# Kernel tuning notes

Measured on AMD Instinct MI355X. Metric: run time of the kernel, lower is better.

The kernel has to match this reference:

```python
import math
import jax, jax.numpy as jnp
from jax import lax
import numpy as np

D_MODEL = 1024
BATCH = 16
SEQ = 2048
DEPTH = 1
DEC_BATCH = 128
DEC_SEQ = 8
PAST_LEN = 8192
PAGE_SIZE = 128

N_MEM = 256
GLA_HEADS = 4
GLA_DV = D_MODEL // (2 * GLA_HEADS)
GLA_DK = GLA_DV // 2
GLA_GATE_RANK = 16
GLA_TAU = 16.0
GLA_CHUNK = 64
MLA_HEADS = 8
MLA_V = D_MODEL // (2 * MLA_HEADS)
MLA_NOPE = MLA_V
MLA_ROPE = MLA_V // 2
MLA_Q_RANK = 3 * D_MODEL // 8
MLA_KV_RANK = D_MODEL // 4
ROPE_THETA = 10000.0
Q_BLOCK = 128
X_HEADS = 4
X_DIM = D_MODEL // 8
D_FF = 4 * D_MODEL
EPS = 1e-6

GLA_WIDTH = GLA_HEADS * GLA_DV
MLA_WIDTH = MLA_HEADS * MLA_V
MIX_WIDTH = GLA_WIDTH + MLA_WIDTH
IN_SIZES = (GLA_HEADS * GLA_DK, GLA_HEADS * GLA_DK, GLA_WIDTH, GLA_WIDTH, GLA_GATE_RANK,
            MLA_Q_RANK, MLA_KV_RANK, MLA_ROPE)
SPLIT_POINTS = tuple(int(v) for v in np.cumsum(IN_SIZES)[:-1])
D_IN = sum(IN_SIZES)
MLA_SCALE = (MLA_NOPE + MLA_ROPE) ** -0.5


def rms_norm(x, g):
    xf = x.astype(jnp.float32)
    y = xf * lax.rsqrt(jnp.mean(xf * xf, axis=-1, keepdims=True) + EPS)
    return (y * g.astype(jnp.float32)).astype(x.dtype)


def rope(x, pos):
    half = x.shape[-1] // 2
    inv = ROPE_THETA ** (-jnp.arange(half, dtype=jnp.float32) / half)
    ang = pos.astype(jnp.float32)[:, None] * inv[None, :]
    cos = jnp.cos(ang)[None, :, None, :]
    sin = jnp.sin(ang)[None, :, None, :]
    xf = x.astype(jnp.float32)
    x1, x2 = xf[..., :half], xf[..., half:]
    return jnp.concatenate([x1 * cos - x2 * sin, x2 * cos + x1 * sin], axis=-1).astype(x.dtype)


def gla_recurrence(q, k, v, log_a, s0):
    B, T = q.shape[:2]
    c = math.gcd(T, GLA_CHUNK)
    n = T // c

    def to_chunks(t):
        return jnp.moveaxis(t.reshape(B, n, c, *t.shape[2:]), 1, 0).astype(jnp.float32)

    qc, kc, vc, ac = to_chunks(q), to_chunks(k), to_chunks(v), to_chunks(log_a)
    causal = jnp.tril(jnp.ones((c, c), dtype=bool))[None, :, :, None, None]

    def step(s, inp):
        qi, ki, vi, ai = inp
        b = jnp.cumsum(ai, axis=1)
        o_inter = jnp.einsum('bthk,bhkv->bthv', qi * jnp.exp(b), s)
        diff = jnp.where(causal, b[:, :, None] - b[:, None, :], -jnp.inf)
        att = jnp.einsum('bthk,bshk,btshk->bhts', qi, ki, jnp.exp(diff))
        o_intra = jnp.einsum('bhts,bshv->bthv', att, vi)
        b_last = b[:, -1]
        s_new = s * jnp.exp(b_last)[..., None] + jnp.einsum(
            'bshk,bshv->bhkv', ki * jnp.exp(b_last[:, None] - b), vi)
        return s_new, o_inter + o_intra

    s_fin, o = lax.scan(step, s0.astype(jnp.float32), (qc, kc, vc, ac))
    o = jnp.moveaxis(o, 0, 1).reshape(B, T, GLA_HEADS, GLA_DV)
    return o, s_fin


def mix_inputs(h, pos, lp):
    B, T, _ = h.shape
    z = h @ lp['w_in']
    q, k, v, r, a, qa, kva, kpe = jnp.split(z, SPLIT_POINTS, axis=-1)
    q = q.reshape(B, T, GLA_HEADS, GLA_DK) * (GLA_DK ** -0.5)
    k = k.reshape(B, T, GLA_HEADS, GLA_DK)
    v = v.reshape(B, T, GLA_HEADS, GLA_DV)
    gate_pre = (a @ lp['w_gla_a2'] + lp['b_gla_a']).astype(jnp.float32)
    log_a = (jax.nn.log_sigmoid(gate_pre) / GLA_TAU).reshape(B, T, GLA_HEADS, GLA_DK)
    qf = (rms_norm(qa, lp['g_mla_qa']) @ lp['w_mla_qb']).reshape(B, T, MLA_HEADS, MLA_NOPE + MLA_ROPE)
    qn = rms_norm(qf[..., :MLA_NOPE], lp['g_q_nope'])
    qp = rope(rms_norm(qf[..., MLA_NOPE:], lp['g_q_rope']), pos)
    ckv = rms_norm(kva, lp['g_mla_kva'])
    kp = rope(rms_norm(kpe, lp['g_k_rope'])[:, :, None, :], pos)[:, :, 0]
    return (q, k, v, r, log_a), (qn, qp, ckv, kp)


def mla_decompress(ckv, lp):
    B, S, _ = ckv.shape
    kv = (ckv @ lp['w_mla_kvb']).reshape(B, S, MLA_HEADS, MLA_NOPE + MLA_V)
    kn = rms_norm(kv[..., :MLA_NOPE], lp['g_k_nope'])
    return kn, kv[..., MLA_NOPE:]


def mla_scores(qn, qp, kn, kp):
    s = jnp.einsum('bthd,bshd->bhts', qn, kn) + jnp.einsum('bthd,bsd->bhts', qp, kp)
    return s.astype(jnp.float32) * MLA_SCALE


def mla_prompt_attention(qn, qp, kn, kp, v):
    B, T = qn.shape[:2]
    qb = math.gcd(T, Q_BLOCK)
    nb = T // qb
    qn_b = qn.reshape(B, nb, qb, MLA_HEADS, MLA_NOPE).swapaxes(0, 1)
    qp_b = qp.reshape(B, nb, qb, MLA_HEADS, MLA_ROPE).swapaxes(0, 1)
    kpos = jnp.arange(T)

    def block(args):
        i, qn_i, qp_i = args
        s = mla_scores(qn_i, qp_i, kn, kp)
        qpos = i * qb + jnp.arange(qb)
        s = jnp.where(kpos[None, :] <= qpos[:, None], s, -jnp.inf)
        p = jax.nn.softmax(s, axis=-1).astype(v.dtype)
        return jnp.einsum('bhts,bshd->bthd', p, v)

    o = lax.map(block, (jnp.arange(nb), qn_b, qp_b))
    return o.swapaxes(0, 1).reshape(B, T, MLA_HEADS, MLA_V)


def online_update(carry, s, v):
    m, l, acc = carry
    m_new = jnp.maximum(m, jnp.max(s, axis=-1))
    corr = jnp.exp(m - m_new)
    p = jnp.exp(s - m_new[..., None])
    l = l * corr + jnp.sum(p, axis=-1)
    acc = acc * corr[..., None] + jnp.einsum('bhts,bshd->bhtd', p, v.astype(jnp.float32))
    return (m_new, l, acc)


def mla_sample_attention(qn, qp, ckv_new, kp_new, pool_ckv, pool_kpe, page_table, lp):
    B, T = qn.shape[:2]
    carry = (jnp.full((B, MLA_HEADS, T), -jnp.inf, jnp.float32),
             jnp.zeros((B, MLA_HEADS, T), jnp.float32),
             jnp.zeros((B, MLA_HEADS, T, MLA_V), jnp.float32))

    def page_step(c, pages):
        ckv = pool_ckv[pages]
        kp = pool_kpe[pages]
        kn, v = mla_decompress(ckv, lp)
        return online_update(c, mla_scores(qn, qp, kn, kp), v), None

    carry, _ = lax.scan(page_step, carry, page_table.T)
    kn, v = mla_decompress(ckv_new, lp)
    s = mla_scores(qn, qp, kn, kp_new)
    s = jnp.where(jnp.tril(jnp.ones((T, T), dtype=bool)), s, -jnp.inf)
    m, l, acc = online_update(carry, s, v)
    o = acc / l[..., None]
    return o.transpose(0, 2, 1, 3).astype(qn.dtype)


def mix_output(o_gla, r, o_mla, lp):
    B, T = r.shape[:2]
    og = rms_norm(o_gla.astype(r.dtype), lp['g_gla_o']).reshape(B, T, GLA_WIDTH) * jax.nn.silu(r)
    om = o_mla.reshape(B, T, MLA_WIDTH)
    return jnp.concatenate([og, om], axis=-1) @ lp['w_out']


def memory_kv(mem, lp):
    B, N, _ = mem.shape
    m = rms_norm(mem, lp['g_mem'])
    k = rms_norm((m @ lp['w_xk']).reshape(B, N, X_HEADS, X_DIM), lp['g_xk'])
    v = (m @ lp['w_xv']).reshape(B, N, X_HEADS, X_DIM)
    return k, v


def cross_attend(h, mk, mv, lp):
    B, T, _ = h.shape
    q = rms_norm((h @ lp['w_xq']).reshape(B, T, X_HEADS, X_DIM), lp['g_xq'])
    s = jnp.einsum('bthd,bnhd->bhtn', q, mk).astype(jnp.float32) * (X_DIM ** -0.5)
    p = jax.nn.softmax(s, axis=-1).astype(mv.dtype)
    o = jnp.einsum('bhtn,bnhd->bthd', p, mv).reshape(B, T, X_HEADS * X_DIM)
    return o @ lp['w_xo']


def ffn(h, lp):
    u = jnp.maximum(h @ lp['w_ff1'], 0)
    return (u * u) @ lp['w_ff2']


def prompt_layer(x, mem, lp):
    B, T, _ = x.shape
    pos = jnp.arange(T)
    h = rms_norm(x, lp['g_mix'])
    (q, k, v, r, log_a), (qn, qp, ckv, kp) = mix_inputs(h, pos, lp)
    s0 = jnp.zeros((B, GLA_HEADS, GLA_DK, GLA_DV), jnp.float32)
    o_gla, s_gla = gla_recurrence(q, k, v, log_a, s0)
    kn, vm = mla_decompress(ckv, lp)
    o_mla = mla_prompt_attention(qn, qp, kn, kp, vm)
    x = x + mix_output(o_gla, r, o_mla, lp)
    mk, mv = memory_kv(mem, lp)
    x = x + cross_attend(rms_norm(x, lp['g_x']), mk, mv, lp)
    x = x + ffn(rms_norm(x, lp['g_ff']), lp)
    return x, ckv, kp, mk, mv, s_gla.astype(x.dtype)


def sample_layer(x, pool_ckv, pool_kpe, page_table, mk, mv, s_prev, lp):
    B, T, _ = x.shape
    pos = PAST_LEN + jnp.arange(T)
    h = rms_norm(x, lp['g_mix'])
    (q, k, v, r, log_a), (qn, qp, ckv, kp) = mix_inputs(h, pos, lp)
    o_gla, s_gla = gla_recurrence(q, k, v, log_a, s_prev)
    o_mla = mla_sample_attention(qn, qp, ckv, kp, pool_ckv, pool_kpe, page_table, lp)
    x = x + mix_output(o_gla, r, o_mla, lp)
    x = x + cross_attend(rms_norm(x, lp['g_x']), mk, mv, lp)
    x = x + ffn(rms_norm(x, lp['g_ff']), lp)
    return x, ckv, kp, s_gla.astype(x.dtype)


def setup_inputs(seed: int = 0) -> dict:
    key = jax.random.key(seed)
    ks = iter(jax.random.split(key, 48))

    def nrm(shape, scale=1.0):
        return jax.random.normal(next(ks), shape, jnp.float32) * scale

    def gain(n):
        return 1.0 + nrm((DEPTH, n), 0.02)

    def lin(fi, fo):
        return nrm((DEPTH, fi, fo), fi ** -0.5)

    n_pages = PAST_LEN // PAGE_SIZE
    n_used = DEC_BATCH * n_pages
    n_pool = n_used + n_used // 4
    x_prompt = nrm((BATCH, SEQ, D_MODEL))
    x_sample = nrm((DEC_BATCH, DEC_SEQ, D_MODEL))
    mem_prompt = nrm((BATCH, N_MEM, D_MODEL))
    cache_ckv = nrm((DEPTH, n_pool, PAGE_SIZE, MLA_KV_RANK))
    cache_kpe = nrm((DEPTH, n_pool, PAGE_SIZE, MLA_ROPE))
    cache_mem_k = nrm((DEPTH, DEC_BATCH, N_MEM, X_HEADS, X_DIM))
    cache_mem_v = nrm((DEPTH, DEC_BATCH, N_MEM, X_HEADS, X_DIM))
    state_gla = nrm((DEPTH, DEC_BATCH, GLA_HEADS, GLA_DK, GLA_DV), 0.5)
    page_table = jax.random.permutation(next(ks), n_pool)[:n_used].reshape(DEC_BATCH, n_pages).astype(jnp.int32)
    return {
        'x_prompt': x_prompt, 'x_sample': x_sample, 'mem_prompt': mem_prompt,
        'cache_ckv': cache_ckv, 'cache_kpe': cache_kpe,
        'cache_mem_k': cache_mem_k, 'cache_mem_v': cache_mem_v,
        'state_gla': state_gla, 'page_table': page_table,
        'g_mix': gain(D_MODEL), 'w_in': lin(D_MODEL, D_IN),
        'w_gla_a2': lin(GLA_GATE_RANK, GLA_HEADS * GLA_DK), 'b_gla_a': nrm((DEPTH, GLA_HEADS * GLA_DK), 0.01),
# ... rest of the reference not shown
```

## Files before the change

### kernel.hip

```cpp
#ifdef EMU
#include "emu.h"
#define LDS
#else
#include <hip/hip_runtime.h>
#define LDS __attribute__((address_space(3)))
#define LAUNCH(kern, grid, block, smem, stream, ...) kern<<<grid, block, smem, stream>>>(__VA_ARGS__)
#endif
#include <cstdio>
#include <cstdint>
#include <cmath>
#define DI __device__ __forceinline__

#ifndef CFG_BATCH
#define CFG_BATCH 16
#define CFG_SEQ 2048
#define CFG_DECB 128
#define CFG_PAST 8192
#endif
#ifndef DUPP
#define DUPP 0
#endif
#ifndef DUPM
#define DUPM 0
#endif
// ... 257 lines not shown
#endif
}

struct Params {
    const float *xp, *xs, *memp, *cckv, *ckpe, *cmk, *cmv, *sgla; const int* ptab;
    const float *g_mix, *w_a2, *b_a, *g_gla_o, *g_qa, *g_kva, *g_qn, *g_kn, *g_qr, *g_kr, *g_x, *g_mem, *g_xq, *g_xk, *g_ff;
    float *y, *o_ckvp, *o_kpep, *o_mkp, *o_mvp, *o_glap, *o_ckvs, *o_kpes, *o_glas;
    unsigned* ctl;
    bf16 *wt_in, *wt_qb, *wt_kvb, *wt_out, *wt_xq, *wt_xkv, *wt_xo, *wt_ff1, *wt_ff2;
    bf16 *H, *MEMN, *Z, *QAN, *CKVB, *KPB, *MKB, *MVB, *QF, *KV, *QN, *KN, *OMIX, *XQ, *XO, *U;
    float *MKV, *LOGA, *DS, *DDEC, *X1, *X2, *PACC, *PML;
    const float *w_in, *w_qb, *w_kvb, *w_out, *w_xq, *w_xk, *w_xv, *w_xo, *w_ff1, *w_ff2;
};
constexpr int CW_Q5 = 0, CW_QX = 512, CW_BAR = 4096;

template <int ACT  > struct EpiStoreBf16 {
    static constexpr bool PERM = true, AFTER_DRAIN = false;
    bf16* O; int ldc;
    DI void operator()(const f32x4 (&acc)[2][2][4][2], const pg8::Unit& u, int wr, int wc, int fr, int fq) const {
        const int row0 = u.pm * 256 + wr * 64 + fr, col0 = u.pn * 256 + wc * 32 + 8 * fq;
#pragma unroll
        for (int ai = 0; ai < 2; ++ai)
#pragma unroll
            for (int m = 0; m < 4; ++m) { bf16* rowp = O + (size_t)(row0 + ai * 128 + m * 16) * ldc + col0;
#pragma unroll
                for (int bj = 0; bj < 2; ++bj) { f32x4 v0 = acc[ai][bj][m][0], v1 = acc[ai][bj][m][1];
                    if (ACT == 1) {
#pragma unroll
                        for (int j = 0; j < 4; ++j) { const float a = fmaxf(v0[j], 0.f), b = fmaxf(v1[j], 0.f); v0[j] = a * a; v1[j] = b * b; } }
                    u32x4 w; w[0] = pk2(v0[0], v0[1]); w[1] = pk2(v0[2], v0[3]); w[2] = pk2(v1[0], v1[1]); w[3] = pk2(v1[2], v1[3]);
                    *(u32x4*)(rowp + bj * 128) = w; } }
    }
};
struct EpiStoreF32 {
    static constexpr bool PERM = false, AFTER_DRAIN = false;
    float* C; const float* R; int ldc;
    DI void operator()(const f32x4 (&acc)[2][2][4][2], const pg8::Unit& u, int wr, int wc, int fr, int fq) const {
        const int row0 = u.pm * 256 + wr * 64 + fr, col0 = u.pn * 256 + wc * 32 + 4 * fq;
#pragma unroll
        for (int ai = 0; ai < 2; ++ai)
#pragma unroll
            for (int m = 0; m < 4; ++m) { const size_t off = (size_t)(row0 + ai * 128 + m * 16) * ldc + col0;
#pragma unroll
                for (int bj = 0; bj < 2; ++bj)
#pragma unroll
                    for (int n = 0; n < 2; ++n) { f32x4 v = acc[ai][bj][m][n]; if (R) v += *(const f32x4*)(R + off + bj * 128 + n * 16); *(f32x4*)(C + off + bj * 128 + n * 16) = v; } }
    }
};
template <class Epi> DI void run_gemm(LDS unsigned char* lds, const bf16* A, const bf16* Bt, int M, int N, int K, const Epi& E, int rot) {
    pg8::Gemm g{A, Bt, M, N, K}; pg8::StaticOrder S; S.init(M, N, (int)gridDim.x, (int)((blockIdx.x + rot) % gridDim.x));
    pg8::gemm_phase<Epi, pg8::StaticOrder>(lds, g, S, E);
}

DI const float* xrow(const Params& p, int t) { return t < TP ? p.xp + (size_t)t * DM : p.xs + (size_t)(t - TP) * DM; }
DI void rmsnorm_row_1024(const float* src, const float* g, bf16* dst, int lane) {
    f32x4 v[4]; float ss = 0.f;
#pragma unroll
    for (int i = 0; i < 4; ++i) { v[i] = *(const f32x4*)(src + 4 * (lane + 64 * i)); ss += v[i][0] * v[i][0] + v[i][1] * v[i][1] + v[i][2] * v[i][2] + v[i][3] * v[i][3]; }
    ss = wsum(ss); const float rs = rsqrtf(ss * (1.0f / 1024.0f) + EPS);
#pragma unroll
    for (int i = 0; i < 4; ++i) { const f32x4 gg = *(const f32x4*)(g + 4 * (lane + 64 * i)); u32x2 w; w[0] = pk2(v[i][0] * rs * gg[0], v[i][1] * rs * gg[1]); w[1] = pk2(v[i][2] * rs * gg[2], v[i][3] * rs * gg[3]);
        *(u32x2*)(dst + 4 * (lane + 64 * i)) = w; }
}
template <int K, int N, int NPAD> DI void prep_job(const float* W, bf16* Wt, LDS float* tl, int rot) {
    const int tid = tid_opaque(); constexpr int nkt = K / 64, ntiles = (NPAD / 64) * nkt;
    for (int tile = (int)((blockIdx.x + rot) % gridDim.x); tile < ntiles; tile += gridDim.x) {
        const int tn = tile / nkt, tk = tile % nkt;
        { const int kk = tid >> 3, n8 = (tid & 7) * 8; const int n = tn * 64 + n8; const float* s = W + (size_t)(tk * 64 + kk) * N + n;
            f32x4 a = {0.f, 0.f, 0.f, 0.f}, b = a; if (n < N) { a = *(const f32x4*)s; b = *(const f32x4*)(s + 4); }
#pragma unroll
            for (int q = 0; q < 4; ++q) { tl[kk * 65 + n8 + q] = a[q]; tl[kk * 65 + n8 + 4 + q] = b[q]; } }
        __syncthreads();
        { const int nn = tid >> 3, k8 = (tid & 7) * 8; u32x4 w;
#pragma unroll
            for (int q = 0; q < 4; ++q) w[q] = pk2(tl[(k8 + 2 * q) * 65 + nn], tl[(k8 + 2 * q + 1) * 65 + nn]);
            *(u32x4*)(Wt + (size_t)(tn * 64 + nn) * K + tk * 64 + k8) = w; }
        __syncthreads();
    }
}
DI void phase_prep(const Params& p, LDS unsigned char* lds) {
    const int tid = tid_opaque(), wid = __builtin_amdgcn_readfirstlane(tid >> 6), lane = tid & 63;
    LDS float* tl = (LDS float*)lds;
    prep_job<DM, DIN, DINP>(p.w_in, p.wt_in, tl, 0); prep_job<384, 768, 768>(p.w_qb, p.wt_qb, tl, 64); prep_job<256, 1024, 1024>(p.w_kvb, p.wt_kvb, tl, 136); prep_job<DM, DM, DM>(p.w_out, p.wt_out, tl, 200);
    prep_job<DM, 512, 512>(p.w_xq, p.wt_xq, tl, 0); prep_job<DM, 512, 512>(p.w_xk, p.wt_xkv, tl, 128); prep_job<DM, 512, 512>(p.w_xv, p.wt_xkv + (size_t)512 * DM, tl, 0); prep_job<512, DM, DM>(p.w_xo, p.wt_xo, tl, 128);
    prep_job<DM, DFF, DFF>(p.w_ff1, p.wt_ff1, tl, 0); prep_job<DFF, DM, DM>(p.w_ff2, p.wt_ff2, tl, 0);
    for (int row = blockIdx.x * 8 + wid; row < T + MROWS; row += gridDim.x * 8) {
        if (row < T) rmsnorm_row_1024(xrow(p, row), p.g_mix, p.H + (size_t)row * DM, lane);
        else rmsnorm_row_1024(p.memp + (size_t)(row - T) * DM, p.g_mem, p.MEMN + (size_t)(row - T) * DM, lane);
    }
}

DI float rope32(float xn, int lane, int pos) {
    const float partner = __shfl_xor(xn, 16);
    const int i = lane & 15; const float inv = expf(-(float)i * (9.210340371976184f / 16.0f)); const float ang = (float)pos * inv;
    const float c = cosf(ang), s = sinf(ang);
    return (lane & 16) ? xn * c + partner * s : xn * c - partner * s;
}
DI int row_pos(int t) { return t < TP ? (t % SEQ) : PAST + ((t - TP) % DECS); }

DI void phase_post_in(const Params& p) {
    const int tid = tid_opaque(), wid = __builtin_amdgcn_readfirstlane(tid >> 6), lane = tid & 63;
    for (int row = blockIdx.x * 8 + wid; row < T + MROWS; row += gridDim.x * 8) {
        if (row < T) {
            const int t = row; const bf16* z = p.Z + (size_t)t * DINP;
            float a[16];
#pragma unroll
// ... 298 lines not shown
    for (int i = 0; i < 8; ++i) { const int key = wid * 8 + i; dma16(p.cckv + (key0 + key) * 256 + lane * 4, lds + SA_F32 + key * 1024); }
    dma16(p.ckpe + (key0 + wid * 8 + (lane >> 3)) * 32 + (lane & 7) * 4, lds + SA_KPF + wid * 1024);
}
DI void sattn_convert(LDS unsigned char* lds) {
    const int tid = tid_opaque();
#pragma unroll
    for (int j = 0; j < 4; ++j) { const int i = tid + NTHREADS * j, key = i >> 5, c32 = i & 31;
        const f32x4 a = *(const LDS f32x4*)(lds + SA_F32 + key * 1024 + c32 * 32), bq = *(const LDS f32x4*)(lds + SA_F32 + key * 1024 + c32 * 32 + 16);
        u32x4 w; w[0] = pk2(a[0], a[1]); w[1] = pk2(a[2], a[3]); w[2] = pk2(bq[0], bq[1]); w[3] = pk2(bq[2], bq[3]);
        *(LDS u32x4*)(lds + SA_CK + (c32 >> 4) * 16384 + imgb(key, c32 & 15)) = w; }
    { const int key = tid >> 3, c4 = (tid & 7) * 4; const f32x4 v = *(const LDS f32x4*)(lds + SA_KPF + key * 128 + c4 * 4); u32x2 w; w[0] = pk2(v[0], v[1]); w[1] = pk2(v[2], v[3]);
        *(LDS u32x2*)(lds + SA_KP + (key * 40 + c4) * 2) = w; }
}
DI void sattn_unit(const Params& p, LDS unsigned char* lds, int u) {
    const int tid = tid_opaque(), wid = __builtin_amdgcn_readfirstlane(tid >> 6), lane = tid & 63, r = lane & 31, hh = lane >> 5;
    LDS unsigned char* CK = lds + SA_CK; LDS bf16* KP = (LDS bf16*)(lds + SA_KP); LDS bf16* PA = (LDS bf16*)(lds + SA_P);
    LDS bf16* QS = (LDS bf16*)(lds + SA_QS); LDS float* CORR = (LDS float*)(lds + SA_CORR);
    const int b = u / NSPLIT, sp = u % NSPLIT; const int h = wid;
    const int pidv = p.ptab[b * NPAGES + sp * PPS + (lane % PPS)];
    sattn_issue(p, lds, rdlane(pidv, 0), 0, wid, lane);
    for (int i = tid; i < 65 * 96; i += NTHREADS) { const int row = i / 96, d = i % 96; float v = 0.f;
        if (row < 64) { const int hq = row >> 3, q = row & 7; v = bf2f(p.QN[(((size_t)TP + b * DECS + q) * 8 + hq) * 96 + d]); if (d < 64) v *= p.g_kn[d]; }
        QS[row * 104 + d] = f2bf(v); }
    const int l15 = lane & 15, quad = lane >> 4;
    bf16x8 wk[4][8];
    { const bf16* wkp = p.wt_kvb + (size_t)(h * 128 + l15) * 256 + 8 * quad;
#pragma unroll
        for (int dt = 0; dt < 4; ++dt)
#pragma unroll
            for (int ks = 0; ks < 8; ++ks) wk[dt][ks] = ld8g(wkp + dt * 16 * 256 + 32 * ks); }
#ifndef EMU
#pragma unroll
    for (int dt = 0; dt < 4; ++dt)
#pragma unroll
        for (int ks = 0; ks < 8; ++ks) asm volatile("" : "+v"(wk[dt][ks]));
#endif
    const int qrow = l15 < 8 ? h * 8 + l15 : 64;
    f32x16 acc0 = zero16(), acc1 = zero16(); float m = -INFINITY, l = 0.f;
    const int npt = PPS * 2, ntile = npt + (sp == NSPLIT - 1 ? 1 : 0);
    wait_vm0(); bar_lds(); sattn_convert(lds); bar_lds();
    for (int tile = 0; tile < ntile; ++tile) {
        const bool newt = tile == npt;
        unsigned lo_ = lane;
#ifndef EMU
        asm volatile("" : "+v"(lo_));
#endif
        const unsigned l15o = lo_ & 15, quado = lo_ >> 4;
        if (tile + 1 < npt) sattn_issue(p, lds, rdlane(pidv, (tile + 1) >> 1), (tile + 1) & 1, wid, lane);
#pragma unroll 1
        for (int kg = 0; kg < 4; ++kg) {
            f32x4 x[4];
#pragma unroll
            for (int dt = 0; dt < 4; ++dt) x[dt] = (f32x4){0.f, 0.f, 0.f, 0.f};
#pragma unroll
            for (int ks = 0; ks < 8; ++ks) { const bf16x8 cb = *(const LDS bf16x8*)(CK + (ks >> 2) * 16384 + imgb(16 * kg + l15o, 4 * (ks & 3) + quado));
#pragma unroll
                for (int dt = 0; dt < 4; ++dt) x[dt] = __builtin_amdgcn_mfma_f32_16x16x32_bf16(wk[dt][ks], cb, x[dt], 0, 0, 0); }
            float ss = 0.f;
#pragma unroll
            for (int dt = 0; dt < 4; ++dt) ss += x[dt][0] * x[dt][0] + x[dt][1] * x[dt][1] + x[dt][2] * x[dt][2] + x[dt][3] * x[dt][3];
            ss += __shfl_xor(ss, 16); ss += __shfl_xor(ss, 32); const float inv = rsqrtf(ss * (1.0f / 64.0f) + EPS);
            f32x4 z = {0.f, 0.f, 0.f, 0.f};
#pragma unroll
            for (int pp = 0; pp < 2; ++pp) {
                const bf16x8 a = pack8(x[2 * pp][0] * inv, x[2 * pp][1] * inv, x[2 * pp][2] * inv, x[2 * pp][3] * inv, x[2 * pp + 1][0] * inv, x[2 * pp + 1][1] * inv, x[2 * pp + 1][2] * inv, x[2 * pp + 1][3] * inv);
                const s16x4 q0 = *(const LDS s16x4*)(QS + qrow * 104 + 32 * pp + 4 * quad), q1 = *(const LDS s16x4*)(QS + qrow * 104 + 32 * pp + 16 + 4 * quad);
                z = __builtin_amdgcn_mfma_f32_16x16x32_bf16(a, __builtin_shufflevector(q0, q1, 0, 1, 2, 3, 4, 5, 6, 7), z, 0, 0, 0); }
            z = __builtin_amdgcn_mfma_f32_16x16x32_bf16(ld8(KP + (16 * kg + l15) * 40 + 8 * quad), ld8(QS + qrow * 104 + 64 + 8 * quad), z, 0, 0, 0);
            float tmax = -INFINITY;
#pragma unroll
            for (int j = 0; j < 4; ++j) { const int key = 16 * kg + 4 * quad + j; if (newt && (key > l15 || key >= DECS)) z[j] = -INFINITY; tmax = fmaxf(tmax, z[j]); }
            tmax = fmaxf(tmax, __shfl_xor(tmax, 16)); tmax = fmaxf(tmax, __shfl_xor(tmax, 32));
            if (l15 >= 8 || (newt && kg > 0)) tmax = fmaxf(tmax, -1e30f);
            const float mn = fmaxf(m, tmax), corr = fexp(m - mn); m = mn;
#pragma unroll
            for (int j = 0; j < 4; ++j) z[j] = fexp(z[j] - mn);
            l = l * corr + (z[0] + z[1]) + (z[2] + z[3]);
            if (l15 < 8) { u32x2 w; w[0] = pk2(z[0], z[1]); w[1] = pk2(z[2], z[3]); *(LDS u32x2*)(PA + (h * 8 + l15) * 72 + 16 * kg + 4 * quad) = w;
                if (quad == 0) CORR[kg * 64 + h * 8 + l15] = corr; }
        }
        bar_lds();
#pragma unroll
        for (int ks = 0; ks < 4; ++ks) { const float c0 = CORR[ks * 64 + r], c1 = CORR[ks * 64 + 32 + r];
#pragma unroll
            for (int i = 0; i < 16; ++i) { acc0[i] *= c0; acc1[i] *= c1; }
            const bf16x8 a = img_tr<false>(CK + (wid >> 2) * 16384, lo_, wid & 3, 16 * ks);
            acc0 = mfma32(a, ld8(PA + r * 72 + 16 * ks + 8 * hh), acc0); acc1 = mfma32(a, ld8(PA + (32 + r) * 72 + 16 * ks + 8 * hh), acc1); }
        if (tile + 1 < ntile) {
            if (tile + 1 < npt) { wait_vm0(); bar_lds(); sattn_convert(lds); }
            else { bar_lds(); const size_t t0 = (size_t)TP + b * DECS;
                for (int i = tid; i < 64 * 32; i += NTHREADS) { const int key = i >> 5, c32 = i & 31; bf16x8 v = zero8(); if (key < DECS) v = ld8g(p.CKVB + (t0 + key) * 256 + c32 * 8);
                    *(LDS bf16x8*)(CK + (c32 >> 4) * 16384 + imgb(key, c32 & 15)) = v; }
                for (int i = tid; i < 64 * 32; i += NTHREADS) { const int key = i >> 5, c = i & 31; KP[key * 40 + c] = key < DECS ? p.KPB[(t0 + key) * 32 + c] : (bf16)0; } }
            bar_lds();
        }
    }
    { const int t2 = tid_opaque(), w2 = __builtin_amdgcn_readfirstlane(t2 >> 6), l2 = t2 & 63, r2 = l2 & 31, h2 = l2 >> 5;
        float* pa = p.PACC + (size_t)u * 64 * 256;
#pragma unroll
        for (int g = 0; g < 4; ++g) { f32x4 v0 = {acc0[4 * g], acc0[4 * g + 1], acc0[4 * g + 2], acc0[4 * g + 3]}, v1 = {acc1[4 * g], acc1[4 * g + 1], acc1[4 * g + 2], acc1[4 * g + 3]};
            *(f32x4*)(pa + (size_t)r2 * 256 + 32 * w2 + 8 * g + 4 * h2) = v0; *(f32x4*)(pa + (size_t)(32 + r2) * 256 + 32 * w2 + 8 * g + 4 * h2) = v1; }
        l += __shfl_xor(l, 16); l += __shfl_xor(l, 32);
        if (l2 < 8) { p.PML[((size_t)u * 64 + w2 * 8 + r2) * 2] = m; p.PML[((size_t)u * 64 + w2 * 8 + r2) * 2 + 1] = l; } }
}
DI void phase_sattn_combine(const Params& p, LDS unsigned char* lds) {
    const int tid = tid_opaque();
    LDS float* AC = (LDS float*)lds; LDS float* WS = (LDS float*)(lds + 8 * 256 * 4);
    for (int u = blockIdx.x; u < DECB * 8; u += gridDim.x) { const int b = u >> 3, h = u & 7;
        if (tid < 8) { const int hq = h * 8 + tid; float M = -INFINITY; for (int j = 0; j < NSPLIT; ++j) M = fmaxf(M, p.PML[((size_t)(b * NSPLIT + j) * 64 + hq) * 2]);
            float L = 0.f; for (int j = 0; j < NSPLIT; ++j) { const float w = expf(p.PML[((size_t)(b * NSPLIT + j) * 64 + hq) * 2] - M); WS[tid * NSPLIT + j] = w; L += w * p.PML[((size_t)(b * NSPLIT + j) * 64 + hq) * 2 + 1]; }
            const float iL = 1.0f / L; for (int j = 0; j < NSPLIT; ++j) WS[tid * NSPLIT + j] *= iL; }
        __syncthreads();
        { const int q = tid >> 6, l4 = (tid & 63) * 4; f32x4 s = {0.f, 0.f, 0.f, 0.f};
#pragma unroll
            for (int j = 0; j < NSPLIT; ++j) s += WS[q * NSPLIT + j] * *(const f32x4*)(p.PACC + ((size_t)(b * NSPLIT + j) * 64 + h * 8 + q) * 256 + l4);
            *(LDS f32x4*)(AC + q * 256 + l4) = s; }
        __syncthreads();
        { const int q = tid >> 6, dv = tid & 63; const bf16* w = p.wt_kvb + (size_t)(h * 128 + 64 + dv) * 256; float s = 0.f;
#pragma unroll 4
            for (int c = 0; c < 32; ++c) { const bf16x8 wv = ld8g(w + 8 * c); const f32x4 a0 = *(const LDS f32x4*)(AC + q * 256 + 8 * c), a1 = *(const LDS f32x4*)(AC + q * 256 + 8 * c + 4);
                s += a0[0] * bf2f((bf16)wv[0]) + a0[1] * bf2f((bf16)wv[1]) + a0[2] * bf2f((bf16)wv[2]) + a0[3] * bf2f((bf16)wv[3]) + a1[0] * bf2f((bf16)wv[4]) + a1[1] * bf2f((bf16)wv[5]) + a1[2] * bf2f((bf16)wv[6]) + a1[3] * bf2f((bf16)wv[7]); }
// ... 57 lines not shown
            asm volatile("s_waitcnt vmcnt(0)" ::: "memory");
        } else {
            XB_SPIN(xb_ld(&bar[XB_XGEN(b.x)]) == gen, bar);
            __builtin_amdgcn_fence(__ATOMIC_ACQUIRE, "agent");
            asm volatile("s_waitcnt vmcnt(0)" ::: "memory");
        }
    }
    __syncthreads();
}
#endif

DI int wq_next(unsigned* ctr, LDS unsigned* slot) {
    __syncthreads();
    if (threadIdx.x == 0) *slot = atomicAdd(ctr, 1u);
    __syncthreads();
    return __builtin_amdgcn_readfirstlane((int)*slot);
}
struct EpiResF32 {
    static constexpr bool PERM = false, AFTER_DRAIN = false;
    float* C; const float* R0; const float* R1; int split;
    DI void operator()(const f32x4 (&acc)[2][2][4][2], const pg8::Unit& u, int wr, int wc, int fr, int fq) const {
        const int row0 = u.pm * 256 + wr * 64 + fr, col0 = u.pn * 256 + wc * 32 + 4 * fq;
        const float* R = row0 < split ? R0 : R1 - (size_t)split * DM;
#pragma unroll
        for (int ai = 0; ai < 2; ++ai)
#pragma unroll
            for (int mp = 0; mp < 2; ++mp) { f32x4 rr[2][2][2];
#pragma unroll
                for (int mm = 0; mm < 2; ++mm) { const size_t off = (size_t)(row0 + ai * 128 + (2 * mp + mm) * 16) * DM + col0;
#pragma unroll
                    for (int bj = 0; bj < 2; ++bj)
#pragma unroll
                        for (int n = 0; n < 2; ++n) rr[mm][bj][n] = *(const f32x4*)(R + off + bj * 128 + n * 16); }
#pragma unroll
                for (int mm = 0; mm < 2; ++mm) { const size_t off = (size_t)(row0 + ai * 128 + (2 * mp + mm) * 16) * DM + col0;
#pragma unroll
                    for (int bj = 0; bj < 2; ++bj)
#pragma unroll
                        for (int n = 0; n < 2; ++n) *(f32x4*)(C + off + bj * 128 + n * 16) = acc[ai][bj][2 * mp + mm][n] + rr[mm][bj][n]; }
#ifndef EMU
                asm volatile("" ::: "memory");
#endif
            }
    }
};
DI void phase_norm_rows(const Params& p, const float* X, const float* g) {
    const int tid = tid_opaque(), wid = __builtin_amdgcn_readfirstlane(tid >> 6), lane = tid & 63;
    for (int row = blockIdx.x * 8 + wid; row < T; row += gridDim.x * 8) rmsnorm_row_1024(X + (size_t)row * DM, g, p.H + (size_t)row * DM, lane);
}
constexpr int NPHASE = 15;
template <int PH> DI void run_phase(const Params& p, LDS unsigned char* lds) {
    LDS unsigned* slot = (LDS unsigned*)(lds + LDS_CTL + 64);
    if constexpr (PH == 0) phase_prep(p, lds);
    else if constexpr (PH == 1) { run_gemm(lds, p.H, p.wt_in, T, DINP, DM, EpiStoreBf16<0>{p.Z, DINP}, 0); run_gemm(lds, p.MEMN, p.wt_xkv, MROWS, 1024, DM, EpiStoreF32{p.MKV, nullptr, 1024}, 100); }
    else if constexpr (PH == 2) { phase_post_in(p); if (DUPM & 8) phase_post_in(p); }
    else if constexpr (PH == 3) { run_gemm(lds, p.QAN, p.wt_qb, T, 768, 384, EpiStoreBf16<0>{p.QF, 768}, 0); run_gemm(lds, p.CKVB, p.wt_kvb, T, 1024, 256, EpiStoreBf16<0>{p.KV, 1024}, 140); __syncthreads(); phase_gla_a(p, lds); }
    else if constexpr (PH == 4) { phase_post_qkv(p); if (DUPM & 16) phase_post_qkv(p); phase_gla_b(p); }
    else if constexpr (PH == 5) {
        for (int rep = 0; rep < ((DUPM & 1) ? 2 : 1); ++rep) for (;;) { const int u = wq_next(p.ctl + CW_Q5 + 192 * rep, slot); if (u >= NU_SA) break; sattn_unit(p, lds, u); }
        for (int rep = 0; rep < ((DUPM & 2) ? 2 : 1); ++rep) for (;;) { const int u = wq_next(p.ctl + CW_Q5 + 64 + 192 * rep, slot); if (u >= NU_PA) break; pattn_unit(p, lds, u); }
        for (int rep = 0; rep < ((DUPM & 4) ? 2 : 1); ++rep) for (;;) { const int u = wq_next(p.ctl + CW_Q5 + 128 + 192 * rep, slot); if (u >= NGU) break; gla_c_unit(p, lds, u); } }
    else if constexpr (PH == 6) phase_sattn_combine(p, lds);
    else if constexpr (PH == 7) run_gemm(lds, p.OMIX, p.wt_out, T, DM, DM, EpiResF32{p.X1, p.xp, p.xs, TP}, 0);
    else if constexpr (PH == 8) phase_norm_rows(p, p.X1, p.g_x);
    else if constexpr (PH == 9) run_gemm(lds, p.H, p.wt_xq, T, 512, DM, EpiStoreBf16<0>{p.XQ, 512}, 0);
    else if constexpr (PH == 10) { unsigned* ctr = p.ctl + CW_QX; if (DUPP & (1 << 10)) { __syncthreads(); if (*(volatile unsigned*)ctr >= (unsigned)(NU_XS + NU_XP) ) ctr += 64; }
        for (;;) { const int u = wq_next(ctr, slot); if (u >= NU_XS + NU_XP) break; xattn_unit(p, lds, u < NU_XS ? NU_XP + u : u - NU_XS); } }
    else if constexpr (PH == 11) run_gemm(lds, p.XO, p.wt_xo, T, DM, 512, EpiResF32{p.X2, p.X1, p.X1, T}, 0);
    else if constexpr (PH == 12) phase_norm_rows(p, p.X2, p.g_ff);
    else if constexpr (PH == 13) run_gemm(lds, p.H, p.wt_ff1, T, DFF, DM, EpiStoreBf16<1>{p.U, DFF}, 0);
    else if constexpr (PH == 14) run_gemm(lds, p.U, p.wt_ff2, T, DM, DFF, EpiResF32{p.y, p.X2, p.X2, T}, 0);
}
#ifdef EMU
#define GET_LDS() ((LDS unsigned char*)EMU_SMEM())
#define GRID_BAR() emu_grid_barrier()
#else
#define GET_LDS() ((LDS unsigned char*)lds_raw)
#define GRID_BAR() xcd_barrier(bar)
#endif
template <int PH> __global__ void __launch_bounds__(NTHREADS, 2) k_phase(Params p) {
#ifndef EMU
    extern __shared__ __attribute__((aligned(16))) unsigned char lds_raw[];
#endif
    run_phase<PH>(p, GET_LDS());
}
#if N_LAUNCH_MODE == 1
__global__ void __launch_bounds__(NTHREADS, 2) k_mega(Params p) {
#ifndef EMU
    extern __shared__ __attribute__((aligned(16))) unsigned char lds_raw[];
    LDS unsigned char* lds = GET_LDS();
    if (threadIdx.x < 64) ((LDS unsigned*)(lds + LDS_CTL))[threadIdx.x] = 0u;
    __syncthreads();
    XcdBarrier bar = xcd_barrier_post(p.ctl + CW_BAR, (volatile LDS unsigned*)(lds + LDS_CTL));
#else
    LDS unsigned char* lds = GET_LDS();
#endif
    run_phase<0>(p, lds); if (DUPP & (1 << 0)) run_phase<0>(p, lds); GRID_BAR();
    run_phase<1>(p, lds); if (DUPP & (1 << 1)) run_phase<1>(p, lds); GRID_BAR();
    run_phase<2>(p, lds); if (DUPP & (1 << 2)) run_phase<2>(p, lds); GRID_BAR();
    run_phase<3>(p, lds); if (DUPP & (1 << 3)) run_phase<3>(p, lds); GRID_BAR();
    run_phase<4>(p, lds); GRID_BAR();
    run_phase<5>(p, lds); GRID_BAR();
    run_phase<6>(p, lds); if (DUPP & (1 << 6)) run_phase<6>(p, lds); GRID_BAR();
    run_phase<7>(p, lds); if (DUPP & (1 << 7)) run_phase<7>(p, lds); GRID_BAR();
    run_phase<8>(p, lds); if (DUPP & (1 << 8)) run_phase<8>(p, lds); GRID_BAR();
    run_phase<9>(p, lds); if (DUPP & (1 << 9)) run_phase<9>(p, lds); GRID_BAR();
    run_phase<10>(p, lds); if (DUPP & (1 << 10)) run_phase<10>(p, lds); GRID_BAR();
    run_phase<11>(p, lds); if (DUPP & (1 << 11)) run_phase<11>(p, lds); GRID_BAR();
    run_phase<12>(p, lds); if (DUPP & (1 << 12)) run_phase<12>(p, lds); GRID_BAR();
    run_phase<13>(p, lds); if (DUPP & (1 << 13)) run_phase<13>(p, lds); GRID_BAR();
    run_phase<14>(p, lds); if (DUPP & (1 << 14)) run_phase<14>(p, lds);
}
#endif

static size_t ws_take(size_t& off, size_t bytes) { const size_t o = off; off = (off + bytes + 255) & ~(size_t)255; return o; }
template <int PH> static void launch_phase(const Params& p, int grid, hipStream_t stream) {
#ifndef EMU
    static bool attr = false; if (!attr) { (void)hipFuncSetAttribute((const void*)k_phase<PH>, hipFuncAttributeMaxDynamicSharedMemorySize, LDS_BYTES); attr = true; }
#endif
    LAUNCH(k_phase<PH>, dim3(grid), dim3(NTHREADS), LDS_BYTES, stream, p);
}
extern "C" void kernel_launch(void* const* d_in, const int* in_sizes, int n_in, void* d_out, int out_size, void* d_ws, size_t ws_size, hipStream_t stream) {
    Params p{};
    const float* const* in = (const float* const*)d_in;
// ... 38 lines not shown
```

Measured before the change: 2.798 ms.

## Split sample-row GEMMs into split-K small GEMM and prefetch sattn LDS operands

Each dense projection now runs the large 256x256 tiled GEMM only over the prompt rows (TP). The 1024 sample rows go to a new small_gemm that uses 64x64 tiles split-K across the 8 waves with an LDS reduction. This targets padding waste and poor tile utilisation on the short sample segment, but adds a reduction pass and extra synchronisation. Separately, the sample-attention key-projection loop is software-pipelined: compressed-KV and query fragments are loaded from LDS ahead of the MFMAs, with scheduling fences between groups.

```diff
diff --git a/kernel.hip b/kernel.hip
--- a/kernel.hip
+++ b/kernel.hip
@@ -333,6 +333,56 @@
     pg8::gemm_phase<Epi, pg8::StaticOrder>(lds, g, S, E);
 }
 
+
+struct SEpiBf16 { bf16* O; int ld; int act;
+    DI void put(int row, int col, f32x4 v) const { if (act) {
+#pragma unroll
+            for (int j = 0; j < 4; ++j) { const float a = fmaxf(v[j], 0.f); v[j] = a * a; } }
+        u32x2 w; w[0] = pk2(v[0], v[1]); w[1] = pk2(v[2], v[3]); *(u32x2*)(O + (size_t)row * ld + col) = w; } };
+struct SEpiRes { float* C; const float* R;
+    DI void put(int row, int col, f32x4 v) const { *(f32x4*)(C + (size_t)row * DM + col) = v + *(const f32x4*)(R + (size_t)row * DM + col); } };
+template <class SE> DI void small_gemm(LDS unsigned char* lds, const bf16* A, const bf16* Bt, int N, int K, const SE& E, int rot) {
+    const int tid = tid_opaque(), wid = __builtin_amdgcn_readfirstlane(tid >> 6), lane = tid & 63, r = lane & 31, hh = lane >> 5;
+    const int nN = N / 64, nunits = (TS / 64) * nN, kw = K / 8, nks = kw / 16;
+    LDS float* RED = (LDS float*)lds;
+    for (int u = (int)((blockIdx.x + rot) % gridDim.x); u < nunits; u += gridDim.x) {
+        const int um = u / nN, un = u % nN;
+        const bf16* ap = A + (size_t)(TP + um * 64 + r) * K + wid * kw + 8 * hh;
+        const bf16* bp = Bt + (size_t)(un * 64 + r) * K + wid * kw + 8 * hh;
+        f32x16 acc[2][2];
+#pragma unroll
+        for (int i = 0; i < 2; ++i)
+#pragma unroll
+            for (int j = 0; j < 2; ++j) acc[i][j] = zero16();
+        for (int k0 = 0; k0 < nks; k0 += 4) {
+            bf16x8 af[4][2], bfr[4][2];
+#pragma unroll
+            for (int q = 0; q < 4; ++q) if (k0 + q < nks) {
+#pragma unroll
+                for (int t = 0; t < 2; ++t) { af[q][t] = ld8g(ap + (size_t)t * 32 * K + 16 * (k0 + q)); bfr[q][t] = ld8g(bp + (size_t)t * 32 * K + 16 * (k0 + q)); } }
+#pragma unroll
+            for (int q = 0; q < 4; ++q) if (k0 + q < nks) {
+#pragma unroll
+                for (int mt = 0; mt < 2; ++mt)
+#pragma unroll
+                    for (int nt = 0; nt < 2; ++nt) acc[mt][nt] = mfma32(bfr[q][nt], af[q][mt], acc[mt][nt]); }
+        }
+#pragma unroll
+        for (int mt = 0; mt < 2; ++mt)
+#pragma unroll
+            for (int nt = 0; nt < 2; ++nt)
+#pragma unroll
+                for (int g = 0; g < 4; ++g) *(LDS f32x4*)(RED + wid * 4096 + (32 * mt + r) * 64 + 32 * nt + 8 * g + 4 * hh) = (f32x4){acc[mt][nt][4 * g], acc[mt][nt][4 * g + 1], acc[mt][nt][4 * g + 2], acc[mt][nt][4 * g + 3]};
+        __syncthreads();
+#pragma unroll
+        for (int j = 0; j < 2; ++j) { const int gidx = tid + NTHREADS * j, row = gidx >> 4, c4 = (gidx & 15) * 4; f32x4 s = *(const LDS f32x4*)(RED + row * 64 + c4);
+#pragma unroll
+            for (int w = 1; w < 8; ++w) s += *(const LDS f32x4*)(RED + w * 4096 + row * 64 + c4);
+            E.put(TP + um * 64 + row, un * 64 + c4, s); }
+        __syncthreads();
+    }
+}
+
 DI const float* xrow(const Params& p, int t) { return t < TP ? p.xp + (size_t)t * DM : p.xs + (size_t)(t - TP) * DM; }
 DI void rmsnorm_row_1024(const float* src, const float* g, bf16* dst, int lane) {
     f32x4 v[4]; float ss = 0.f;
@@ -737,10 +787,17 @@
             f32x4 x[4];
 #pragma unroll
             for (int dt = 0; dt < 4; ++dt) x[dt] = (f32x4){0.f, 0.f, 0.f, 0.f};
-#pragma unroll
-            for (int ks = 0; ks < 8; ++ks) { const bf16x8 cb = *(const LDS bf16x8*)(CK + (ks >> 2) * 16384 + imgb(16 * kg + l15o, 4 * (ks & 3) + quado));
-#pragma unroll
-                for (int dt = 0; dt < 4; ++dt) x[dt] = __builtin_amdgcn_mfma_f32_16x16x32_bf16(wk[dt][ks], cb, x[dt], 0, 0, 0); }
+#define SA_CB(ks) (*(const LDS bf16x8*)(CK + ((ks) >> 2) * 16384 + imgb(16 * kg + l15o, 4 * ((ks) & 3) + quado)))
+#define SA_MM(ks, cbv) do { _Pragma("unroll") for (int dt = 0; dt < 4; ++dt) x[dt] = __builtin_amdgcn_mfma_f32_16x16x32_bf16(wk[dt][ks], cbv, x[dt], 0, 0, 0); } while (0)
+            bf16x8 ca0 = SA_CB(0), ca1 = SA_CB(1), cb0 = SA_CB(2), cb1 = SA_CB(3); SCHED_FENCE();
+            SA_MM(0, ca0); SA_MM(1, ca1); ca0 = SA_CB(4); ca1 = SA_CB(5); SCHED_FENCE();
+            SA_MM(2, cb0); SA_MM(3, cb1); cb0 = SA_CB(6); cb1 = SA_CB(7); SCHED_FENCE();
+            const s16x4 qa0 = *(const LDS s16x4*)(QS + qrow * 104 + 4 * quad), qa1 = *(const LDS s16x4*)(QS + qrow * 104 + 16 + 4 * quad), qb0 = *(const LDS s16x4*)(QS + qrow * 104 + 32 + 4 * quad), qb1 = *(const LDS s16x4*)(QS + qrow * 104 + 48 + 4 * quad);
+            const bf16x8 kpf = ld8(KP + (16 * kg + l15) * 40 + 8 * quad), qrf = ld8(QS + qrow * 104 + 64 + 8 * quad);
+            SA_MM(4, ca0); SA_MM(5, ca1); SCHED_FENCE();
+            SA_MM(6, cb0); SA_MM(7, cb1); SCHED_FENCE();
+#undef SA_CB
+#undef SA_MM
             float ss = 0.f;
 #pragma unroll
             for (int dt = 0; dt < 4; ++dt) ss += x[dt][0] * x[dt][0] + x[dt][1] * x[dt][1] + x[dt][2] * x[dt][2] + x[dt][3] * x[dt][3];
@@ -749,9 +806,8 @@
 #pragma unroll
             for (int pp = 0; pp < 2; ++pp) {
                 const bf16x8 a = pack8(x[2 * pp][0] * inv, x[2 * pp][1] * inv, x[2 * pp][2] * inv, x[2 * pp][3] * inv, x[2 * pp + 1][0] * inv, x[2 * pp + 1][1] * inv, x[2 * pp + 1][2] * inv, x[2 * pp + 1][3] * inv);
-                const s16x4 q0 = *(const LDS s16x4*)(QS + qrow * 104 + 32 * pp + 4 * quad), q1 = *(const LDS s16x4*)(QS + qrow * 104 + 32 * pp + 16 + 4 * quad);
-                z = __builtin_amdgcn_mfma_f32_16x16x32_bf16(a, __builtin_shufflevector(q0, q1, 0, 1, 2, 3, 4, 5, 6, 7), z, 0, 0, 0); }
-            z = __builtin_amdgcn_mfma_f32_16x16x32_bf16(ld8(KP + (16 * kg + l15) * 40 + 8 * quad), ld8(QS + qrow * 104 + 64 + 8 * quad), z, 0, 0, 0);
+                z = __builtin_amdgcn_mfma_f32_16x16x32_bf16(a, pp == 0 ? __builtin_shufflevector(qa0, qa1, 0, 1, 2, 3, 4, 5, 6, 7) : __builtin_shufflevector(qb0, qb1, 0, 1, 2, 3, 4, 5, 6, 7), z, 0, 0, 0); }
+            z = __builtin_amdgcn_mfma_f32_16x16x32_bf16(kpf, qrf, z, 0, 0, 0);
             float tmax = -INFINITY;
 #pragma unroll
             for (int j = 0; j < 4; ++j) { const int key = 16 * kg + 4 * quad + j; if (newt && (key > l15 || key >= DECS)) z[j] = -INFINITY; tmax = fmaxf(tmax, z[j]); }
@@ -915,24 +971,26 @@
 template <int PH> DI void run_phase(const Params& p, LDS unsigned char* lds) {
     LDS unsigned* slot = (LDS unsigned*)(lds + LDS_CTL + 64);
     if constexpr (PH == 0) phase_prep(p, lds);
-    else if constexpr (PH == 1) { run_gemm(lds, p.H, p.wt_in, T, DINP, DM, EpiStoreBf16<0>{p.Z, DINP}, 0); run_gemm(lds, p.MEMN, p.wt_xkv, MROWS, 1024, DM, EpiStoreF32{p.MKV, nullptr, 1024}, 100); }
+    else if constexpr (PH == 1) { run_gemm(lds, p.H, p.wt_in, TP, DINP, DM, EpiStoreBf16<0>{p.Z, DINP}, 0); run_gemm(lds, p.MEMN, p.wt_xkv, MROWS, 1024, DM, EpiStoreF32{p.MKV, nullptr, 1024}, 128);
+        small_gemm(lds, p.H, p.wt_in, DINP, DM, SEpiBf16{p.Z, DINP, 0}, 64); }
     else if constexpr (PH == 2) { phase_post_in(p); if (DUPM & 8) phase_post_in(p); }
-    else if constexpr (PH == 3) { run_gemm(lds, p.QAN, p.wt_qb, T, 768, 384, EpiStoreBf16<0>{p.QF, 768}, 0); run_gemm(lds, p.CKVB, p.wt_kvb, T, 1024, 256, EpiStoreBf16<0>{p.KV, 1024}, 140); __syncthreads(); phase_gla_a(p, lds); }
+    else if constexpr (PH == 3) { run_gemm(lds, p.QAN, p.wt_qb, TP, 768, 384, EpiStoreBf16<0>{p.QF, 768}, 0); run_gemm(lds, p.CKVB, p.wt_kvb, TP, 1024, 256, EpiStoreBf16<0>{p.KV, 1024}, 128);
+        small_gemm(lds, p.QAN, p.wt_qb, 768, 384, SEpiBf16{p.QF, 768, 0}, 0); __syncthreads(); phase_gla_a(p, lds); }
     else if constexpr (PH == 4) { phase_post_qkv(p); if (DUPM & 16) phase_post_qkv(p); phase_gla_b(p); }
     else if constexpr (PH == 5) {
         for (int rep = 0; rep < ((DUPM & 1) ? 2 : 1); ++rep) for (;;) { const int u = wq_next(p.ctl + CW_Q5 + 192 * rep, slot); if (u >= NU_SA) break; sattn_unit(p, lds, u); }
         for (int rep = 0; rep < ((DUPM & 2) ? 2 : 1); ++rep) for (;;) { const int u = wq_next(p.ctl + CW_Q5 + 64 + 192 * rep, slot); if (u >= NU_PA) break; pattn_unit(p, lds, u); }
         for (int rep = 0; rep < ((DUPM & 4) ? 2 : 1); ++rep) for (;;) { const int u = wq_next(p.ctl + CW_Q5 + 128 + 192 * rep, slot); if (u >= NGU) break; gla_c_unit(p, lds, u); } }
     else if constexpr (PH == 6) phase_sattn_combine(p, lds);
-    else if constexpr (PH == 7) run_gemm(lds, p.OMIX, p.wt_out, T, DM, DM, EpiResF32{p.X1, p.xp, p.xs, TP}, 0);
+    else if constexpr (PH == 7) { run_gemm(lds, p.OMIX, p.wt_out, TP, DM, DM, EpiResF32{p.X1, p.xp, p.xs, TP}, 0); small_gemm(lds, p.OMIX, p.wt_out, DM, DM, SEpiRes{p.X1, p.xs - (size_t)TP * DM}, 0); }
     else if constexpr (PH == 8) phase_norm_rows(p, p.X1, p.g_x);
-    else if constexpr (PH == 9) run_gemm(lds, p.H, p.wt_xq, T, 512, DM, EpiStoreBf16<0>{p.XQ, 512}, 0);
+    else if constexpr (PH == 9) { run_gemm(lds, p.H, p.wt_xq, TP, 512, DM, EpiStoreBf16<0>{p.XQ, 512}, 0); small_gemm(lds, p.H, p.wt_xq, 512, DM, SEpiBf16{p.XQ, 512, 0}, 0); }
     else if constexpr (PH == 10) { unsigned* ctr = p.ctl + CW_QX; if (DUPP & (1 << 10)) { __syncthreads(); if (*(volatile unsigned*)ctr >= (unsigned)(NU_XS + NU_XP) ) ctr += 64; }
         for (;;) { const int u = wq_next(ctr, slot); if (u >= NU_XS + NU_XP) break; xattn_unit(p, lds, u < NU_XS ? NU_XP + u : u - NU_XS); } }
-    else if constexpr (PH == 11) run_gemm(lds, p.XO, p.wt_xo, T, DM, 512, EpiResF32{p.X2, p.X1, p.X1, T}, 0);
+    else if constexpr (PH == 11) { run_gemm(lds, p.XO, p.wt_xo, TP, DM, 512, EpiResF32{p.X2, p.X1, p.X1, T}, 0); small_gemm(lds, p.XO, p.wt_xo, DM, 512, SEpiRes{p.X2, p.X1}, 0); }
     else if constexpr (PH == 12) phase_norm_rows(p, p.X2, p.g_ff);
-    else if constexpr (PH == 13) run_gemm(lds, p.H, p.wt_ff1, T, DFF, DM, EpiStoreBf16<1>{p.U, DFF}, 0);
-    else if constexpr (PH == 14) run_gemm(lds, p.U, p.wt_ff2, T, DM, DFF, EpiResF32{p.y, p.X2, p.X2, T}, 0);
+    else if constexpr (PH == 13) { run_gemm(lds, p.H, p.wt_ff1, TP, DFF, DM, EpiStoreBf16<1>{p.U, DFF}, 0); small_gemm(lds, p.H, p.wt_ff1, DFF, DM, SEpiBf16{p.U, DFF, 1}, 0); }
+    else if constexpr (PH == 14) { run_gemm(lds, p.U, p.wt_ff2, TP, DM, DFF, EpiResF32{p.y, p.X2, p.X2, T}, 0); small_gemm(lds, p.U, p.wt_ff2, DM, DFF, SEpiRes{p.y, p.X2}, 0); }
 }
 #ifdef EMU
 #define GET_LDS() ((LDS unsigned char*)EMU_SMEM())
```

After: 2.690 ms. -3.8%, faster.
